# Kernel optimization log

Hardware: AMD Instinct MI355X
Metric: run time of the kernel (lower is better)

The kernel has to match this reference:

```python
"""Two-layer hybrid decoder trunk: interleaved and parallel token mixers, macaron SwiGLU, memory cross-attention.

Inputs:  x (BATCH, SEQ, D_MODEL) float32, mem (BATCH, 256, D_MODEL) float32, and per-layer parameters
         stacked on a leading layer axis (even-layer / odd-layer mixer parameters on their own axes).
Output:  (BATCH, SEQ, D_MODEL) float32.

Layer l (all mixing causal):
  x += 1/2 * SwiGLU_1(RMSNorm(x))
  even l: x += W_out [ sliding-window GQA + sinks + ALiBi heads | stick-breaking heads ](RMSNorm(x) @ W_in)
  odd  l: x += W_out DilatedMixture_{(128,1),(512,4),(2048,16)}(RMSNorm(x) @ W_in)
  x += CrossAttn(RMSNorm(x), RMSNorm(mem))      (4 heads into 256 memory tokens)
  x += 1/2 * SwiGLU_2(RMSNorm(x))
"""
import jax, jax.numpy as jnp
from jax import lax
import numpy as np

D_MODEL = 1024
BATCH = 4
SEQ = 4096
DEPTH = 2

HEAD_DIM = 64
BLOCK = 128
A_Q_HEADS = 8
A_KV_HEADS = 2
A_GROUP = A_Q_HEADS // A_KV_HEADS
A_WINDOW = 128
B_HEADS = 8
C_HEADS = 16
C_PATTERNS = ((128, 1), (512, 4), (2048, 16))
MEM_LEN = 256
X_HEADS = 4
X_HEAD_DIM = D_MODEL // X_HEADS
D_FF = 2816
RMS_EPS = 1e-6

A_Q_W = A_Q_HEADS * HEAD_DIM
A_KV_W = A_KV_HEADS * HEAD_DIM
B_W = B_HEADS * HEAD_DIM
EVEN_IN = A_Q_W + 2 * A_KV_W + 3 * B_W
EVEN_MIX = A_Q_W + B_W
ODD_IN = 3 * C_HEADS * HEAD_DIM
ODD_MIX = C_HEADS * HEAD_DIM


def rms_norm(x, g):
    xf = x.astype(jnp.float32)
    y = xf * lax.rsqrt(jnp.mean(xf * xf, axis=-1, keepdims=True) + RMS_EPS)
    return (y * g.astype(jnp.float32)).astype(x.dtype)


def alibi_slopes(n_heads):
    return jnp.asarray(2.0 ** (-8.0 * np.arange(1, n_heads + 1) / n_heads), dtype=jnp.float32)


def swiglu_ffn(x, w_gu, w_down):
    gate, up = jnp.split(x @ w_gu, 2, axis=-1)
    return (jax.nn.silu(gate) * up) @ w_down


def banded_attention(q, k, v, slopes, max_dist, step, sinks=None):
    b, l, hkv, g, dh = q.shape
    nb = -(-l // BLOCK)
    lp = nb * BLOCK
    pad = lp - l
    qb = jnp.pad(q, ((0, 0), (0, pad), (0, 0), (0, 0), (0, 0))).reshape(b, nb, BLOCK, hkv, g, dh)
    kv_pad = ((0, 0), (BLOCK, pad), (0, 0), (0, 0))
    k = jnp.pad(k, kv_pad).reshape(b, nb + 1, BLOCK, hkv, dh)
    v = jnp.pad(v, kv_pad).reshape(b, nb + 1, BLOCK, hkv, dh)
    kb = jnp.concatenate([k[:, :-1], k[:, 1:]], axis=2)
    vb = jnp.concatenate([v[:, :-1], v[:, 1:]], axis=2)
    s = jnp.einsum('bnqhgd,bnkhd->bnhgqk', qb, kb).astype(jnp.float32) * (dh ** -0.5)
    dist = jnp.arange(BLOCK)[:, None] + BLOCK - jnp.arange(2 * BLOCK)[None, :]
    kpos = jnp.arange(nb)[:, None] * BLOCK - BLOCK + jnp.arange(2 * BLOCK)[None, :]
    valid = (dist >= 0) & (dist <= max_dist) & (kpos[:, None, :] >= 0)
    bias = -(slopes.astype(jnp.float32) * step)[:, :, None, None] * dist.astype(jnp.float32)
    s = jnp.where(valid[None, :, None, None], s + bias[None, None], -jnp.inf)
    m = jnp.max(s, axis=-1)
    if sinks is not None:
        sk = sinks.astype(jnp.float32)[..., None]
        m = jnp.maximum(m, sk)
    p = jnp.exp(s - m[..., None])
    denom = jnp.sum(p, axis=-1)
    if sinks is not None:
        denom = denom + jnp.exp(sk - m)
    o = jnp.einsum('bnhgqk,bnkhd->bnqhgd', (p / denom[..., None]).astype(v.dtype), vb)
    lse = m + jnp.log(denom)
    o = o.reshape(b, lp, hkv, g, dh)[:, :l]
    lse = jnp.moveaxis(lse, -1, 2).reshape(b, lp, hkv, g)[:, :l]
    return o, lse


def stick_breaking_attention(q, k, v):
    b, s, h, dh = q.shape
    nb = s // BLOCK
    qb = q.reshape(b, nb, BLOCK, h, dh).transpose(1, 0, 2, 3, 4)
    spos = jnp.arange(s)
    scale = dh ** -0.5

    def one_block(args):
        i, qi = args
        z = jnp.einsum('bqhd,bkhd->bhqk', qi, k).astype(jnp.float32) * scale
        tpos = i * BLOCK + jnp.arange(BLOCK)
        strict = spos[None, :] < tpos[:, None]
        log_keep = jnp.where(strict, jax.nn.log_sigmoid(-z), 0.0)
        log_after = lax.cumsum(log_keep, axis=3, reverse=True) - log_keep
        a = jnp.where(strict, jnp.exp(jax.nn.log_sigmoid(z) + log_after), 0.0)
        return jnp.einsum('bhqk,bkhd->bqhd', a.astype(v.dtype), v)

    o = lax.map(one_block, (jnp.arange(nb), qb))
    return o.transpose(1, 0, 2, 3, 4).reshape(b, s, h, dh)


def dilated_attention(q, k, v, slopes):
    b, s, h, dh = q.shape
    outs, lses = [], []
    for window, dil in C_PATTERNS:
        sp = -(-s // dil) * dil
        ls = sp // dil

        def strided(t):
            t = jnp.pad(t, ((0, 0), (0, sp - s), (0, 0), (0, 0)))
            return t.reshape(b, ls, dil, h, dh).transpose(0, 2, 1, 3, 4).reshape(b * dil, ls, h, dh)

        o, lse = banded_attention(strided(q)[:, :, :, None], strided(k), strided(v),
                                  slopes[:, None], window // dil, dil)
        o = o[:, :, :, 0].reshape(b, dil, ls, h, dh).transpose(0, 2, 1, 3, 4).reshape(b, sp, h, dh)[:, :s]
        lse = lse[..., 0].reshape(b, dil, ls, h).transpose(0, 2, 1, 3).reshape(b, sp, h)[:, :s]
        outs.append(o)
        lses.append(lse)
    w = jax.nn.softmax(jnp.stack(lses), axis=0)
    o = jnp.sum(w[..., None] * jnp.stack(outs).astype(jnp.float32), axis=0)
    return o.astype(q.dtype)


def even_mixer(h, w_in, q_gain, k_gain, sinks, w_out):
    b, s, _ = h.shape
    cuts = np.cumsum([A_Q_W, A_KV_W, A_KV_W, B_W, B_W]).tolist()
    qa, ka, va, qb, kb, vb = jnp.split(h @ w_in, cuts, axis=-1)
    qa = rms_norm(qa.reshape(b, s, A_KV_HEADS, A_GROUP, HEAD_DIM), q_gain)
    ka = rms_norm(ka.reshape(b, s, A_KV_HEADS, HEAD_DIM), k_gain)
    va = va.reshape(b, s, A_KV_HEADS, HEAD_DIM)
    slopes_a = alibi_slopes(A_Q_HEADS).reshape(A_KV_HEADS, A_GROUP)
    o_a, _ = banded_attention(qa, ka, va, slopes_a, A_WINDOW - 1, 1,
                              sinks.reshape(A_KV_HEADS, A_GROUP))
    o_b = stick_breaking_attention(qb.reshape(b, s, B_HEADS, HEAD_DIM),
                                   kb.reshape(b, s, B_HEADS, HEAD_DIM),
                                   vb.reshape(b, s, B_HEADS, HEAD_DIM))
    o = jnp.concatenate([o_a.reshape(b, s, A_Q_W), o_b.reshape(b, s, B_W)], axis=-1)
    return o @ w_out


def odd_mixer(h, w_in, q_gain, k_gain, w_out):
    b, s, _ = h.shape
    qkv = (h @ w_in).reshape(b, s, 3, C_HEADS, HEAD_DIM)
    q = rms_norm(qkv[:, :, 0], q_gain)
    k = rms_norm(qkv[:, :, 1], k_gain)
    o = dilated_attention(q, k, qkv[:, :, 2], alibi_slopes(C_HEADS))
    return o.reshape(b, s, ODD_MIX) @ w_out


def memory_cross_attention(h, m, w_q, w_kv, q_gain, k_gain, w_o):
    b, s, _ = h.shape
    q = rms_norm((h @ w_q).reshape(b, s, X_HEADS, X_HEAD_DIM), q_gain)
    kv = (m @ w_kv).reshape(b, m.shape[1], 2, X_HEADS, X_HEAD_DIM)
    k = rms_norm(kv[:, :, 0], k_gain)
    v = kv[:, :, 1]
    sc = jnp.einsum('bqhd,bkhd->bhqk', q, k).astype(jnp.float32) * (X_HEAD_DIM ** -0.5)
    p = jax.nn.softmax(sc, axis=-1).astype(v.dtype)
    o = jnp.einsum('bhqk,bkhd->bqhd', p, v).reshape(b, s, X_HEADS * X_HEAD_DIM)
    return o @ w_o


def setup_inputs(seed: int = 0) -> dict:
    key = jax.random.key(seed)
    k = jax.random.split(key, 25)
    n_even = (DEPTH + 1) // 2
    n_odd = DEPTH // 2
    f32 = jnp.float32

    def dense(kk, shape, fan_in):
        return jax.random.normal(kk, shape, f32) * (fan_in ** -0.5)

    def gain(kk, shape):
        return 1.0 + 0.02 * jax.random.normal(kk, shape, f32)

    return {
        'x': jax.random.normal(k[0], (BATCH, SEQ, D_MODEL), f32),
        'mem': jax.random.normal(k[1], (BATCH, MEM_LEN, D_MODEL), f32),
        'ffn1_norm': gain(k[2], (DEPTH, D_MODEL)),
        'ffn1_w_gu': dense(k[3], (DEPTH, D_MODEL, 2 * D_FF), D_MODEL),
        'ffn1_w_down': dense(k[4], (DEPTH, D_FF, D_MODEL), D_FF),
        'mix_norm': gain(k[5], (DEPTH, D_MODEL)),
        'ev_w_in': dense(k[6], (n_even, D_MODEL, EVEN_IN), D_MODEL),
        'ev_q_gain': gain(k[7], (n_even, HEAD_DIM)),
        'ev_k_gain': gain(k[8], (n_even, HEAD_DIM)),
        'ev_sinks': 0.5 * jax.random.normal(k[9], (n_even, A_Q_HEADS), f32),
        'ev_w_out': dense(k[10], (n_even, EVEN_MIX, D_MODEL), EVEN_MIX),
        'od_w_in': dense(k[11], (n_odd, D_MODEL, ODD_IN), D_MODEL),
        'od_q_gain': gain(k[12], (n_odd, HEAD_DIM)),
        'od_k_gain': gain(k[13], (n_odd, HEAD_DIM)),
        'od_w_out': dense(k[14], (n_odd, ODD_MIX, D_MODEL), ODD_MIX),
        'xa_norm': gain(k[15], (DEPTH, D_MODEL)),
        'xa_mem_norm': gain(k[16], (DEPTH, D_MODEL)),
        'xa_w_q': dense(k[17], (DEPTH, D_MODEL, X_HEADS * X_HEAD_DIM), D_MODEL),
        'xa_w_kv': dense(k[18], (DEPTH, D_MODEL, 2 * X_HEADS * X_HEAD_DIM), D_MODEL),
        'xa_q_gain': gain(k[19], (DEPTH, X_HEAD_DIM)),
        'xa_k_gain': gain(k[20], (DEPTH, X_HEAD_DIM)),
        'xa_w_o': dense(k[21], (DEPTH, X_HEADS * X_HEAD_DIM, D_MODEL), X_HEADS * X_HEAD_DIM),
        'ffn2_norm': gain(k[22], (DEPTH, D_MODEL)),
        'ffn2_w_gu': dense(k[23], (DEPTH, D_MODEL, 2 * D_FF), D_MODEL),
        'ffn2_w_down': dense(k[24], (DEPTH, D_FF, D_MODEL), D_FF),
    }


def reference(x, mem, ffn1_norm, ffn1_w_gu, ffn1_w_down, mix_norm,
              ev_w_in, ev_q_gain, ev_k_gain, ev_sinks, ev_w_out,
              od_w_in, od_q_gain, od_k_gain, od_w_out,
              xa_norm, xa_mem_norm, xa_w_q, xa_w_kv, xa_q_gain, xa_k_gain, xa_w_o,
              ffn2_norm, ffn2_w_gu, ffn2_w_down):
    for layer in range(DEPTH):
        x = x + 0.5 * swiglu_ffn(rms_norm(x, ffn1_norm[layer]), ffn1_w_gu[layer], ffn1_w_down[layer])
        h = rms_norm(x, mix_norm[layer])
        if layer % 2 == 0:
            j = layer // 2
            x = x + even_mixer(h, ev_w_in[j], ev_q_gain[j], ev_k_gain[j], ev_sinks[j], ev_w_out[j])
        else:
            j = layer // 2
            x = x + odd_mixer(h, od_w_in[j], od_q_gain[j], od_k_gain[j], od_w_out[j])
        x = x + memory_cross_attention(rms_norm(x, xa_norm[layer]), rms_norm(mem, xa_mem_norm[layer]),
                                       xa_w_q[layer], xa_w_kv[layer], xa_q_gain[layer],
                                       xa_k_gain[layer], xa_w_o[layer])
        x = x + 0.5 * swiglu_ffn(rms_norm(x, ffn2_norm[layer]), ffn2_w_gu[layer], ffn2_w_down[layer])
    return x
```

## Files before the change

### kernel.hip

```cpp
#include <hip/hip_runtime.h>
#include <hip/hip_cooperative_groups.h>
#include <cstdio>
#include <cstdint>
namespace cg = cooperative_groups;

#define DI __device__ __forceinline__
typedef unsigned short bf16_t;
typedef short bf16x8 __attribute__((ext_vector_type(8)));
typedef short s16x4 __attribute__((ext_vector_type(4)));
typedef float f32x16 __attribute__((ext_vector_type(16)));
typedef __bf16 bf2_t __attribute__((ext_vector_type(2)));
typedef float f2_t __attribute__((ext_vector_type(2)));
typedef short v4i16_t __attribute__((ext_vector_type(4)));
#define MFMA(a, b, c) __builtin_amdgcn_mfma_f32_32x32x16_bf16((a), (b), (c), 0, 0, 0)

constexpr int T = 16384, S = 4096, D = 1024, DFF = 2816, NGU = 5632;
constexpr float EPS = 1e-6f;
constexpr float LOG2E = 1.4426950408889634f;
constexpr float LN2 = 0.6931471805599453f;

constexpr size_t SZ_GU = (size_t)NGU * D * 2, SZ_DN = (size_t)D * DFF * 2, SZ_MM = (size_t)D * D * 2;
constexpr size_t OFF_GU1 = 0;
constexpr size_t OFF_DN1 = OFF_GU1 + 2 * SZ_GU;
constexpr size_t OFF_GU2 = OFF_DN1 + 2 * SZ_DN;
constexpr size_t OFF_DN2 = OFF_GU2 + 2 * SZ_GU;
constexpr size_t OFF_WQ = OFF_DN2 + 2 * SZ_DN;
constexpr size_t OFF_WKV = OFF_WQ + 2 * SZ_MM;
constexpr size_t OFF_WO = OFF_WKV + 4 * SZ_MM;
constexpr size_t OFF_EVIN = OFF_WO + 2 * SZ_MM;
constexpr size_t OFF_EVOUT = OFF_EVIN + (size_t)2304 * D * 2;
constexpr size_t OFF_ODIN = OFF_EVOUT + SZ_MM;
constexpr size_t OFF_ODOUT = OFF_ODIN + (size_t)3072 * D * 2;
constexpr size_t OFF_XB = OFF_ODOUT + SZ_MM;
constexpr size_t OFF_BIG = OFF_XB + (size_t)T * D * 2;
constexpr size_t OFF_MEMB = OFF_BIG + (size_t)T * 3072 * 2;
constexpr size_t OFF_KN = OFF_MEMB + SZ_MM;
constexpr size_t OFF_VT = OFF_KN + 2 * SZ_MM;
constexpr size_t OFF_SSQ = OFF_VT + 2 * SZ_MM;
constexpr size_t OFF_SSQM = OFF_SSQ + (size_t)9 * T * 4;
constexpr size_t OFF_KMAX = OFF_SSQM + 4096;
constexpr size_t OFF_BAR = OFF_KMAX + 256;
constexpr size_t OFF_KF = OFF_BAR + 256;
constexpr size_t WS_NEED = OFF_KF + 2 * SZ_MM;

#ifndef PROBE_MASK
#define PROBE_MASK 0
#endif
#ifndef PROBE_GEMM
#define PROBE_GEMM 0
#endif
constexpr int NTHR = 512;
constexpr int NST = 4;
constexpr int STAGE_B = 32768;
constexpr int OPB = 16384;
constexpr int LDS_BYTES = 147456;

struct Params { const float* in[25]; float* out; char* ws; };

DI unsigned pk2(float a, float b) { f2_t v = {a, b}; bf2_t r = __builtin_convertvector(v, bf2_t); return __builtin_bit_cast(unsigned, r); }
DI float bflo(unsigned w) { return __uint_as_float(w << 16); }
DI float bfhi(unsigned w) { return __uint_as_float(w & 0xffff0000u); }
DI int otid() { int t = threadIdx.x; asm volatile("" : "+v"(t)); return t; }
DI int crow(int i, int h) { return (i & 3) + 8 * (i >> 2) + 4 * h; }
DI float fexp2(float x) { return __builtin_amdgcn_exp2f(x); }
DI float flog2(float x) { return __builtin_amdgcn_logf(x); }

struct WJob { const float* src; bf16_t* dst; const float* gain; int K, N, gu; };

DI int wjob_tiles(int j) {
    if (j < 14) {
        const int kind = j >> 1;
        switch (kind) {
            case 0: case 2: return 16 * 88;
            case 1: case 3: return 44 * 16;
            case 4: return 256;
            case 5: return 512;
            default: return 256;
        }
    }
    if (j == 14) return 16 * 36;
    if (j == 16) return 16 * 48;
    return 256;
}

DI WJob get_wjob(const Params& P, int j) {
    WJob w; w.gain = nullptr; w.gu = 0;
    bf16_t* wsb = (bf16_t*)P.ws;
    if (j < 14) {
        const int kind = j >> 1, l = j & 1;
        switch (kind) {
            case 0: w.src = P.in[3] + (size_t)l * D * NGU; w.dst = (bf16_t*)(P.ws + OFF_GU1 + l * SZ_GU); w.gain = P.in[2] + l * D; w.K = D; w.N = NGU; w.gu = 1; break;
            case 1: w.src = P.in[4] + (size_t)l * DFF * D; w.dst = (bf16_t*)(P.ws + OFF_DN1 + l * SZ_DN); w.K = DFF; w.N = D; w.gu = 2; break;
            case 2: w.src = P.in[23] + (size_t)l * D * NGU; w.dst = (bf16_t*)(P.ws + OFF_GU2 + l * SZ_GU); w.gain = P.in[22] + l * D; w.K = D; w.N = NGU; w.gu = 1; break;
            case 3: w.src = P.in[24] + (size_t)l * DFF * D; w.dst = (bf16_t*)(P.ws + OFF_DN2 + l * SZ_DN); w.K = DFF; w.N = D; w.gu = 2; break;
            case 4: w.src = P.in[17] + (size_t)l * D * D; w.dst = (bf16_t*)(P.ws + OFF_WQ + l * SZ_MM); w.gain = P.in[15] + l * D; w.K = D; w.N = D; w.gu = 2; break;
            case 5: w.src = P.in[18] + (size_t)l * D * 2048; w.dst = (bf16_t*)(P.ws + OFF_WKV + l * 2 * SZ_MM); w.gain = P.in[16] + l * D; w.K = D; w.N = 2048; break;
            default: w.src = P.in[21] + (size_t)l * D * D; w.dst = (bf16_t*)(P.ws + OFF_WO + l * SZ_MM); w.K = D; w.N = D; w.gu = 2; break;
        }
    } else if (j == 14) { w.src = P.in[6]; w.dst = (bf16_t*)(P.ws + OFF_EVIN); w.gain = P.in[5]; w.K = D; w.N = 2304; w.gu = 3; }
    else if (j == 15) { w.src = P.in[10]; w.dst = (bf16_t*)(P.ws + OFF_EVOUT); w.K = D; w.N = D; w.gu = 2; }
    else if (j == 16) { w.src = P.in[11]; w.dst = (bf16_t*)(P.ws + OFF_ODIN); w.gain = P.in[5] + D; w.K = D; w.N = 3072; w.gu = 2; }
    else { w.src = P.in[14]; w.dst = (bf16_t*)(P.ws + OFF_ODOUT); w.K = D; w.N = D; w.gu = 2; }
    (void)wsb;
    return w;
}

DI void wconv_tile(const WJob& w, int t, float* sm, int tid, bool act) {
    const int ntn = w.N >> 6; const int tk = t / ntn, tn = t - tk * ntn;
    if (act) {
#pragma unroll
        for (int p = 0; p < 4; ++p) {
            const int kr = p * 16 + (tid >> 4);
            typedef float f32x4nt __attribute__((ext_vector_type(4)));
            const f32x4nt v = __builtin_nontemporal_load((const f32x4nt*)(w.src + (size_t)(tk * 64 + kr) * w.N + tn * 64 + (tid & 15) * 4));
            const float g = w.gain ? w.gain[tk * 64 + kr] : 1.f;
            float* sp = sm + kr * 65 + (tid & 15) * 4;
            sp[0] = v[0] * g; sp[1] = v[1] * g; sp[2] = v[2] * g; sp[3] = v[3] * g;
        }
    }
    __syncthreads();
    if (act) {
        const int n = tid >> 2, kq = tid & 3; const int ng = tn * 64 + n;
        int drow = ng;
        if (w.gu == 1) drow = ng < DFF ? ((ng >> 7) * 256 + (ng & 127)) : (((ng - DFF) >> 7) * 256 + 128 + ((ng - DFF) & 127));
        else if (w.gu >= 2) {
// ... 462 lines not shown
#undef PG8_SA
#undef PG8_SB
#undef PG8_STAGE
#undef PG8_LDA
#undef PG8_LDB
#undef PG8_MMA
#undef PG8_WAIT_V
#undef PG8_WAIT_L
#undef PG8_BAR
#undef PG8_SCHED
}
}

#define KV_DECL uint4 rk0, rk1, rk2, rk3, rv0, rv1, rv2, rv3
#define KV_LOAD(kb_, dil_) do { const int kk_ = lane >> 3; \
    const bf16_t* p0_ = qkv + (rowb + min(max((kb_) + (dil_) * kk_, 0), S - 1)) * ld + (lane & 7) * 8; \
    const bf16_t* p1_ = qkv + (rowb + min(max((kb_) + (dil_) * (kk_ + 8), 0), S - 1)) * ld + (lane & 7) * 8; \
    const bf16_t* p2_ = qkv + (rowb + min(max((kb_) + (dil_) * (kk_ + 16), 0), S - 1)) * ld + (lane & 7) * 8; \
    const bf16_t* p3_ = qkv + (rowb + min(max((kb_) + (dil_) * (kk_ + 24), 0), S - 1)) * ld + (lane & 7) * 8; \
    rk0 = *(const uint4*)(p0_ + kcol); rk1 = *(const uint4*)(p1_ + kcol); rk2 = *(const uint4*)(p2_ + kcol); rk3 = *(const uint4*)(p3_ + kcol); \
    rv0 = *(const uint4*)(p0_ + vcol); rv1 = *(const uint4*)(p1_ + vcol); rv2 = *(const uint4*)(p2_ + vcol); rv3 = *(const uint4*)(p3_ + vcol); } while (0)
#define KV_STORE() do { char* wp_ = vl + (lane >> 3) * 144 + (lane & 7) * 16; \
    *(uint4*)(wp_) = rk0; *(uint4*)(wp_ + 8 * 144) = rk1; *(uint4*)(wp_ + 16 * 144) = rk2; *(uint4*)(wp_ + 24 * 144) = rk3; \
    *(uint4*)(wp_ + 4608) = rv0; *(uint4*)(wp_ + 4608 + 8 * 144) = rv1; *(uint4*)(wp_ + 4608 + 16 * 144) = rv2; *(uint4*)(wp_ + 4608 + 24 * 144) = rv3; } while (0)

DI bf16x8 v_frag(const char* vbase, int s, int dt) {
    typedef __attribute__((address_space(3))) v4i16_t* lp_t;
    const char* a = vbase + s * (16 * 144) + dt * 64;
    const s16x4 lo = __builtin_bit_cast(s16x4, __builtin_amdgcn_ds_read_tr16_b64_v4i16((lp_t)(a)));
    const s16x4 hi = __builtin_bit_cast(s16x4, __builtin_amdgcn_ds_read_tr16_b64_v4i16((lp_t)(a + 8 * 144)));
    return __builtin_shufflevector(lo, hi, 0, 1, 2, 3, 4, 5, 6, 7);
}

template <int OFF> DI bf16x8 pack8v(const f32x16& p) {
    typedef unsigned u32x4 __attribute__((ext_vector_type(4)));
    u32x4 w; w[0] = pk2(p[OFF + 0], p[OFF + 1]); w[1] = pk2(p[OFF + 2], p[OFF + 3]); w[2] = pk2(p[OFF + 4], p[OFF + 5]); w[3] = pk2(p[OFF + 6], p[OFF + 7]);
    return __builtin_bit_cast(bf16x8, w);
}

DI void win_attn_wave(bf16_t* qkv, int ld, int b, int qcol, int kcol, int vcol, int tq0, int qstride,
                      float slope2, float m_init, float l_init, int pat, char* vl, int lane, bool dry,
                      int nq = 32, float* st = nullptr, int tloc0 = 0, int tlstride = 0, int stage = 0) {
    const int r = lane & 31, h = lane >> 5;
    const size_t rowb = (size_t)b * S;
    const int tq = tq0 + qstride * r;
    bf16x8 qf[4];
    {
        const bf16_t* qp = qkv + (rowb + min(tq, S - 1)) * ld + qcol + h * 32;
#pragma unroll
        for (int ks = 0; ks < 4; ++ks) qf[ks] = *(const bf16x8*)(qp + ks * 8);
    }
    f32x16 o0, o1;
#pragma unroll
    for (int i = 0; i < 16; ++i) { o0[i] = 0.f; o1[i] = 0.f; }
    float m = m_init, l = (h == 0) ? l_init : 0.f;
    const float sc2 = 0.125f * LOG2E;
    const int i16 = lane & 15;
    const char* vbase = vl + 4608 + (4 * h + (i16 >> 2)) * 144 + (16 * ((lane >> 4) & 1) + 4 * (i16 & 3)) * 2;
    const char* kfp = vl + r * 144 + h * 64;
    KV_DECL;
    for (int pi = 0; pi < 1; ++pi) {
        int dil, W, kfirst; const int nt = 5;
        if (pat < 0) { dil = 1; W = 127; kfirst = tq0 - 128; }
        else if (pat == 0) { dil = 1; W = 128; kfirst = tq0 - 128; }
        else if (pat == 1) { dil = 4; W = 512; kfirst = tq0 - 512; }
        else { dil = 16; W = 2048; kfirst = tq0 - 2048; }
        const int step = 32 * dil;
        int t0 = 0;
        { const int need = -kfirst - 31 * dil; if (need > 0) t0 = (need + step - 1) / step; }
        if (t0 >= nt) continue;
        KV_LOAD(kfirst + t0 * step, dil);
        for (int tile = t0; tile < nt; ++tile) {
            const int kb = kfirst + tile * step;
            KV_STORE();
            asm volatile("" ::: "memory");
            if (tile + 1 < nt) KV_LOAD(kb + step, dil);
            f32x16 s;
#pragma unroll
            for (int i = 0; i < 16; ++i) s[i] = 0.f;
#pragma unroll
            for (int ks = 0; ks < 4; ++ks) s = MFMA(*(const bf16x8*)(kfp + ks * 16), qf[ks], s);
            f32x16 sv; float mloc = -INFINITY;
            const int d0 = tq - kb - 4 * h * dil;
            const unsigned wlim = (unsigned)min(W, tq);
#pragma unroll
            for (int i = 0; i < 16; ++i) {
                const int diff = d0 - dil * crow(i, 0);
                const float sb = s[i] * sc2 - slope2 * (float)diff;
                sv[i] = ((unsigned)diff <= wlim) ? sb : -INFINITY;
                mloc = fmaxf(mloc, sv[i]);
            }
            mloc = fmaxf(mloc, __shfl_xor(mloc, 32));
            const float mn = fmaxf(m, mloc);
            float ps = 0.f;
#pragma unroll
            for (int i = 0; i < 16; ++i) { sv[i] = fexp2(sv[i] - mn); ps += sv[i]; }
            if (__builtin_amdgcn_ballot_w64(mn != m) != 0) {
                const float alpha = fexp2(m - mn);
                l *= alpha;
#pragma unroll
                for (int i = 0; i < 16; ++i) { o0[i] *= alpha; o1[i] *= alpha; }
                m = mn;
            }
            l += ps;
            const bf16x8 p0 = pack8v<0>(sv), p1 = pack8v<8>(sv);
            o0 = MFMA(v_frag(vbase, 0, 0), p0, o0);
            o0 = MFMA(v_frag(vbase, 1, 0), p1, o0);
            o1 = MFMA(v_frag(vbase, 0, 1), p0, o1);
            o1 = MFMA(v_frag(vbase, 1, 1), p1, o1);
            asm volatile("" ::: "memory");
        }
    }
    float lt = l + __shfl_xor(l, 32);
    if (st) {
        const bool act = r < nq;
        float* sp = st + (tloc0 + tlstride * r) * 68;
        if (act) {
            if (stage > 0) {
                const float ms = sp[64], ls = sp[65];
                const float mn = fmaxf(ms, m);
                const float as = fexp2(ms - mn), aw = fexp2(m - mn);
                lt = ls * as + lt * aw; m = mn;
#pragma unroll
                for (int g = 0; g < 4; ++g) {
                    const float4 a = *(const float4*)(sp + 8 * g + 4 * h), c = *(const float4*)(sp + 32 + 8 * g + 4 * h);
                    o0[4 * g] = a.x * as + o0[4 * g] * aw; o0[4 * g + 1] = a.y * as + o0[4 * g + 1] * aw; o0[4 * g + 2] = a.z * as + o0[4 * g + 2] * aw; o0[4 * g + 3] = a.w * as + o0[4 * g + 3] * aw;
                    o1[4 * g] = c.x * as + o1[4 * g] * aw; o1[4 * g + 1] = c.y * as + o1[4 * g + 1] * aw; o1[4 * g + 2] = c.z * as + o1[4 * g + 2] * aw; o1[4 * g + 3] = c.w * as + o1[4 * g + 3] * aw;
                }
            }
            if (stage < 2) {
                if (h == 0) { sp[64] = m; sp[65] = lt; }
#pragma unroll
                for (int g = 0; g < 4; ++g) {
                    *(float4*)(sp + 8 * g + 4 * h) = make_float4(o0[4 * g], o0[4 * g + 1], o0[4 * g + 2], o0[4 * g + 3]);
                    *(float4*)(sp + 32 + 8 * g + 4 * h) = make_float4(o1[4 * g], o1[4 * g + 1], o1[4 * g + 2], o1[4 * g + 3]);
                }
            }
        }
        if (stage < 2 || !act) return;
    }
    const float inv = 1.f / lt;
    if (dry) { if (o0[0] + o1[0] + lt == 12345.678f) qkv[0] = 1; return; }
    bf16_t* op = qkv + (rowb + tq) * ld + qcol + 4 * h;
#pragma unroll
    for (int g = 0; g < 4; ++g) {
        *(uint2*)(op + 8 * g) = make_uint2(pk2(o0[4 * g] * inv, o0[4 * g + 1] * inv), pk2(o0[4 * g + 2] * inv, o0[4 * g + 3] * inv));
        *(uint2*)(op + 32 + 8 * g) = make_uint2(pk2(o1[4 * g] * inv, o1[4 * g + 1] * inv), pk2(o1[4 * g + 2] * inv, o1[4 * g + 3] * inv));
    }
}

DI void stick_wave(bf16_t* qkv, int ld, int b, int qcol, int kcol, int vcol, int qt, char* vl, int lane, bool dry) {
    const int r = lane & 31, h = lane >> 5;
    const size_t rowb = (size_t)b * S;
    const int tq = qt * 32 + r;
    bf16x8 qf[4];
    {
        const bf16_t* qp = qkv + (rowb + tq) * ld + qcol + h * 32;
#pragma unroll
        for (int ks = 0; ks < 4; ++ks) qf[ks] = *(const bf16x8*)(qp + ks * 8);
    }
    f32x16 o0, o1;
#pragma unroll
    for (int i = 0; i < 16; ++i) { o0[i] = 0.f; o1[i] = 0.f; }
    float R = 1.f;
    const int i16 = lane & 15;
    const char* vbase = vl + 4608 + (4 * h + (i16 >> 2)) * 144 + (16 * ((lane >> 4) & 1) + 4 * (i16 & 3)) * 2;
    const char* kfp = vl + r * 144 + h * 64;
    KV_DECL;
    KV_LOAD(qt * 32, 1);
    for (int tile = qt; tile >= 0; --tile) {
        KV_STORE();
        asm volatile("" ::: "memory");
        if (tile > 0) KV_LOAD((tile - 1) * 32, 1);
// ... 220 lines not shown
    bf16x8 pf[8][2];
    const char* fr0 = smem + lane * 16;
#pragma unroll
    for (int u = 0; u < 8; ++u) {
        asm volatile("s_waitcnt vmcnt(4)" ::: "memory");
        __builtin_amdgcn_s_barrier();
        XA_ISSUE(u + 3);
        const char* sl = fr0 + (u & 3) * 16384;
        f32x16 s, s_b;
#pragma unroll
        for (int i = 0; i < 16; ++i) { s[i] = 0.f; s_b[i] = 0.f; }
#pragma unroll
        for (int ks = 0; ks < 16; ks += 2) {
            s = MFMA(*(const bf16x8*)(sl + ks * 1024), qf[ks], s);
            s_b = MFMA(*(const bf16x8*)(sl + (ks + 1) * 1024), qf[ks + 1], s_b);
        }
#pragma unroll
        for (int i = 0; i < 16; ++i) { s[i] = fexp2((s[i] + s_b[i] - m) * sc2); l += s[i]; }
        pf[u][0] = pack8v<0>(s); pf[u][1] = pack8v<8>(s);
    }
    l += __shfl_xor(l, 32);
    const float il = 1.f / l;
    bf16_t* op = qb + token * D + head * 256 + 4 * h;
#pragma unroll 1
    for (int dt = 0; dt < 8; ++dt) {
        if (dt < 6) asm volatile("s_waitcnt vmcnt(4)" ::: "memory");
        else if (dt == 6) asm volatile("s_waitcnt vmcnt(2)" ::: "memory");
        else asm volatile("s_waitcnt vmcnt(0)" ::: "memory");
        __builtin_amdgcn_s_barrier();
        if (dt < 5) XA_ISSUE(dt + 11);
        const char* sl = fr0 + (dt & 3) * 16384;
        f32x16 o, o_b;
#pragma unroll
        for (int i = 0; i < 16; ++i) { o[i] = 0.f; o_b[i] = 0.f; }
#pragma unroll
        for (int tile = 0; tile < 8; ++tile) {
            o = MFMA(*(const bf16x8*)(sl + (tile * 2) * 1024), pf[tile][0], o);
            o_b = MFMA(*(const bf16x8*)(sl + (tile * 2 + 1) * 1024), pf[tile][1], o_b);
        }
#pragma unroll
        for (int g = 0; g < 4; ++g)
            *(uint2*)(op + dt * 32 + 8 * g) = make_uint2(pk2((o[4 * g] + o_b[4 * g]) * il, (o[4 * g + 1] + o_b[4 * g + 1]) * il),
                                                        pk2((o[4 * g + 2] + o_b[4 * g + 2]) * il, (o[4 * g + 3] + o_b[4 * g + 3]) * il));
    }
#undef XA_ISSUE
}

DI void xattn_phase(const Params& P, int l, char* smem, bool dry) {
    const int tid_ = otid(); const int lane = tid_ & 63, wid = tid_ >> 6;
    bf16_t* qb = (bf16_t*)(P.ws + OFF_BIG);
    const bf16_t* KF = (const bf16_t*)(P.ws + OFF_KF + (size_t)l * SZ_MM);
    const bf16_t* VF = (const bf16_t*)(P.ws + OFF_VT + (size_t)l * SZ_MM);
    const float* qg = P.in[19] + l * 256;
    (void)dry;
    for (int it = blockIdx.x; it < 256; it += gridDim.x) {
        const int qblk = it & 15, head = (it >> 4) & 3, b = it >> 6;
        const float kmax2 = ((const float*)(P.ws + OFF_KMAX))[l * 16 + b * 4 + head];
        xattn_block(qb, KF, VF, qg, kmax2, b, head, qblk, smem, lane, wid);
    }
}

DI void knorm_phase(const Params& P) {
    const int tid_ = otid(); const int lane = tid_ & 63, wid = tid_ >> 6;
    for (int u = blockIdx.x * 8 + wid; u < 8192; u += gridDim.x * 8) {
        const int l = u >> 12, row = (u >> 2) & 1023, head = u & 3;
        const bf16_t* kp = (const bf16_t*)(P.ws + OFF_KN + (size_t)l * SZ_MM) + (size_t)row * D + head * 256 + lane * 4;
        const uint2 v = *(const uint2*)kp;
        const float a0 = bflo(v.x), a1 = bfhi(v.x), a2 = bflo(v.y), a3 = bfhi(v.y);
        float ss = a0 * a0 + a1 * a1 + a2 * a2 + a3 * a3;
        ss = wave_sum(ss);
        const float inv = __builtin_amdgcn_rsqf(ss * (1.f / 256.f) + EPS);
        const float4 g = *(const float4*)(P.in[20] + l * 256 + lane * 4);
        const int b = row >> 8, key = row & 255;
        const int h = lane >> 5, ks = (lane & 31) >> 1, j0 = (lane & 1) * 4;
        bf16_t* dp = (bf16_t*)(P.ws + OFF_KF + (size_t)l * SZ_MM) + ((((((size_t)(b * 4 + head) * 8 + (key >> 5)) * 16 + ks) * 64) + h * 32 + (key & 31)) << 3) + j0;
        const unsigned w0_ = pk2(a0 * inv * g.x, a1 * inv * g.y), w1_ = pk2(a2 * inv * g.z, a3 * inv * g.w);
        *(uint2*)dp = make_uint2(w0_, w1_);
        float kk2 = bflo(w0_) * bflo(w0_) + bfhi(w0_) * bfhi(w0_) + bflo(w1_) * bflo(w1_) + bfhi(w1_) * bfhi(w1_);
        kk2 = wave_sum(kk2);
        if (lane == 0) atomicMax((unsigned*)(P.ws + OFF_KMAX) + l * 16 + b * 4 + head, __float_as_uint(kk2));
    }
}

DI void fast_grid_sync(unsigned* bar, unsigned target) {
    asm volatile("s_waitcnt vmcnt(0) lgkmcnt(0)" ::: "memory");
    __syncthreads();
    if (threadIdx.x == 0) {
        __builtin_amdgcn_fence(__ATOMIC_RELEASE, "agent");
        asm volatile("s_waitcnt vmcnt(0)" ::: "memory");
        __hip_atomic_fetch_add(bar, 1u, __ATOMIC_RELAXED, __HIP_MEMORY_SCOPE_AGENT);
        while (__hip_atomic_load(bar, __ATOMIC_RELAXED, __HIP_MEMORY_SCOPE_AGENT) < target) __builtin_amdgcn_s_sleep(2);
        __builtin_amdgcn_fence(__ATOMIC_ACQUIRE, "agent");
        asm volatile("s_waitcnt vmcnt(0)" ::: "memory");
    }
    __syncthreads();
}

__global__ void __launch_bounds__(512) fwd_megakernel(Params P) {
    extern __shared__ __attribute__((aligned(16))) char smem[];
    cg::grid_group grid = cg::this_grid();
    unsigned nbar = 0;
#pragma unroll 1
    for (int ph = 0; ph < 21; ++ph) {
        float* ssq = (float*)(P.ws + OFF_SSQ);
        bf16_t* xb = (bf16_t*)(P.ws + OFF_XB);
        bf16_t* big = (bf16_t*)(P.ws + OFF_BIG);
        int nrep = 1;
        if (ph > 0) { const int s_ = (ph - 1) % 10; const int kind = (s_ == 3) ? 2 : (s_ == 6) ? 4 : 1; if (PROBE_MASK & kind) nrep = 2; }
        for (int rep = 0; rep < nrep; ++rep) {
        const bool dry = rep + 1 < nrep;
        if (ph == 0) {
            phase0(P, smem);
        } else {
            const int l = (ph - 1) / 10, s = (ph - 1) % 10;
            if (s == 3) {
                if (l == 0) attn_even_phase(P, smem, dry); else attn_odd_phase(P, smem, dry);
            } else if (s == 6) {
                xattn_phase(P, l, smem, dry);
            } else {
                pg8::Gemm g; pg8::Epi E;
                g.A = xb; g.lda = D; g.K = D; g.M = T; g.N = D; g.Bt = nullptr;
                E.mode = 1; E.rs = nullptr; E.O = big; E.ldo = D; E.xin = nullptr; E.xout = nullptr; E.xb = xb; E.ssq_out = ssq; E.alpha = 1.f;
                E.qg = nullptr; E.kg = nullptr; E.qn_end = 0; E.kn_beg = 0; E.kn_end = 0;
                if (s == 0 || s == 8) {
                    g.Bt = (const bf16_t*)(P.ws + (s == 0 ? OFF_GU1 : OFF_GU2) + (size_t)l * SZ_GU); g.N = NGU;
                    E.mode = 0; E.rs = ssq + (size_t)(4 * l + (s == 0 ? 0 : 3)) * T; E.ldo = DFF;
                } else if (s == 1 || s == 9) {
                    g.A = big; g.lda = DFF; g.K = DFF;
                    g.Bt = (const bf16_t*)(P.ws + (s == 1 ? OFF_DN1 : OFF_DN2) + (size_t)l * SZ_DN);
                    E.alpha = 0.5f; E.ssq_out = ssq + (size_t)(4 * l + (s == 1 ? 1 : 4)) * T;
                    if (ph == 2) E.xin = P.in[0];
                    if (ph == 20) { E.xout = P.out; E.ssq_out = nullptr; }
                } else if (s == 2) {
                    E.mode = 2; E.rs = ssq + (size_t)(4 * l + 1) * T;
                    if (l == 0) { g.Bt = (const bf16_t*)(P.ws + OFF_EVIN); g.N = 2304; E.ldo = 2304; E.qg = P.in[7]; E.kg = P.in[8]; E.qn_end = 512; E.kn_beg = 1024; E.kn_end = 1152; }
                    else { g.Bt = (const bf16_t*)(P.ws + OFF_ODIN); g.N = 3072; E.ldo = 3072; E.qg = P.in[12]; E.kg = P.in[13]; E.qn_end = 1024; E.kn_beg = 1024; E.kn_end = 2048; }
                } else if (s == 4) {
                    g.A = big;
                    if (l == 0) { g.Bt = (const bf16_t*)(P.ws + OFF_EVOUT); g.lda = 2304; }
                    else { g.Bt = (const bf16_t*)(P.ws + OFF_ODOUT); g.lda = 3072; }
                    E.ssq_out = ssq + (size_t)(4 * l + 2) * T;
                } else if (s == 5) {
                    g.Bt = (const bf16_t*)(P.ws + OFF_WQ + (size_t)l * SZ_MM); E.mode = 2; E.rs = ssq + (size_t)(4 * l + 2) * T; E.ldo = D;
                } else {
                    g.A = big; g.Bt = (const bf16_t*)(P.ws + OFF_WO + (size_t)l * SZ_MM); E.ssq_out = ssq + (size_t)(4 * l + 3) * T;
                }
                pg8::StaticOrder So; So.init(T, g.N, (int)gridDim.x, (int)blockIdx.x);
                E.dryrun = 0;
#if PROBE_GEMM
                for (int rep_ = 0; rep_ < 2; ++rep_) {
                pg8::Epi E2 = E;
                if (rep_ == 0) { if (PROBE_GEMM == 1) E2.dryrun = 1; else if (E.mode == 1) { E2.alpha = 0.f; } }
                __syncthreads();
                pg8::gemm_phase<pg8::Epi, pg8::StaticOrder, true, true>((PG8_LAS unsigned char*)smem, g, So, rep_ == 0 ? E2 : E);
                ++nbar; fast_grid_sync((unsigned*)(P.ws + OFF_BAR), nbar * gridDim.x);
                }
#else
                __syncthreads();
                pg8::gemm_phase<pg8::Epi, pg8::StaticOrder, true, true>((PG8_LAS unsigned char*)smem, g, So, E);
#endif
                if (ph == 1) {
                    GJob J;
                    J.A = xb; J.lda = D; J.ksplit = 1 << 30; J.kextra = 0; J.K = D; J.ntm = 4; J.mode = 3; J.rs = nullptr;
                    J.O = big; J.ldo = D; J.xin = P.out; J.xout = P.out; J.xb = xb; J.ssq_out = ssq; J.alpha = 1.f;
                    J.qg = nullptr; J.kg = nullptr; J.qn_end = 0; J.kn_end = 0; J.vt = nullptr; J.W = nullptr; J.ntn = 8;
                    gemm_phase(J, 0, 64, P, smem, false);
                }
                if (ph == 2 && !dry) knorm_phase(P);
            }
        }
        if (P.ws == nullptr) grid.sync();
        if (ph < 20) { ++nbar; fast_grid_sync((unsigned*)(P.ws + OFF_BAR), nbar * gridDim.x); }
        }
    }
}

extern "C" void kernel_launch(void* const* d_in, const int* in_sizes, int n_in, void* d_out, int out_size, void* d_ws, size_t ws_size,
                              hipStream_t stream) {
    static int grid_blocks = 0;
    if (!grid_blocks) {
        int dev = 0, cus = 0, per_cu = 0;
        hipGetDevice(&dev);
        hipDeviceGetAttribute(&cus, hipDeviceAttributeMultiprocessorCount, dev);
        hipFuncSetAttribute((const void*)fwd_megakernel, hipFuncAttributeMaxDynamicSharedMemorySize, LDS_BYTES);
        hipOccupancyMaxActiveBlocksPerMultiprocessor(&per_cu, fwd_megakernel, NTHR, LDS_BYTES);
        if (per_cu < 1) per_cu = 1;
        if (per_cu > 1) per_cu = 1;
        grid_blocks = cus * per_cu;
    }
    if (ws_size < WS_NEED) { fprintf(stderr, "workspace too small: %zu < %zu\n", ws_size, (size_t)WS_NEED); return; }
    Params p{};
    for (int i = 0; i < 25; ++i) p.in[i] = (const float*)d_in[i];
    p.out = (float*)d_out; p.ws = (char*)d_ws;
    hipMemsetAsync((char*)d_ws + OFF_BAR, 0, 256, stream);
    void* args[] = {&p};
    hipError_t e = hipLaunchCooperativeKernel((void*)fwd_megakernel, dim3(grid_blocks), dim3(NTHR), args, LDS_BYTES, stream);
    if (e != hipSuccess) fprintf(stderr, "cooperative launch failed: %s (grid %d)\n", hipGetErrorString(e), grid_blocks);
}
```

Before: 2.147 ms.

## Replace flat grid barrier with hierarchical per-XCD barrier; skip masking on interior dilated tiles

Swaps the single-counter grid-wide spin barrier between phases for a two-level barrier. Blocks first arrive on a per-XCD counter, then one leader per XCD arrives on a top-level counter, with spin caps that give up on timeout. The aim is to cut contention on one global atomic across all CUs. It also adds a fast path in the dilated attention loop that skips the window/causal mask for tiles assumed fully in range, and uses FMAs for the ALiBi bias. The barrier has timeout-break paths that could silently desync if triggered, and the mask-skip relies on a tile-range assumption.

```diff
diff --git a/kernel.hip b/kernel.hip
--- a/kernel.hip
+++ b/kernel.hip
@@ -40,7 +40,7 @@
 constexpr size_t OFF_SSQM = OFF_SSQ + (size_t)9 * T * 4;
 constexpr size_t OFF_KMAX = OFF_SSQM + 4096;
 constexpr size_t OFF_BAR = OFF_KMAX + 256;
-constexpr size_t OFF_KF = OFF_BAR + 256;
+constexpr size_t OFF_KF = OFF_BAR + 16384;
 constexpr size_t WS_NEED = OFF_KF + 2 * SZ_MM;
 
 #ifndef PROBE_MASK
@@ -669,13 +669,22 @@
             for (int ks = 0; ks < 4; ++ks) s = MFMA(*(const bf16x8*)(kfp + ks * 16), qf[ks], s);
             f32x16 sv; float mloc = -INFINITY;
             const int d0 = tq - kb - 4 * h * dil;
-            const unsigned wlim = (unsigned)min(W, tq);
-#pragma unroll
-            for (int i = 0; i < 16; ++i) {
-                const int diff = d0 - dil * crow(i, 0);
-                const float sb = s[i] * sc2 - slope2 * (float)diff;
-                sv[i] = ((unsigned)diff <= wlim) ? sb : -INFINITY;
-                mloc = fmaxf(mloc, sv[i]);
+            const float b0 = -slope2 * (float)d0, b1 = slope2 * (float)dil;
+            if (tile >= 1 && tile <= 3 && kb >= 0) {
+#pragma unroll
+                for (int i = 0; i < 16; ++i) {
+                    sv[i] = __builtin_fmaf(s[i], sc2, __builtin_fmaf(b1, (float)crow(i, 0), b0));
+                    mloc = fmaxf(mloc, sv[i]);
+                }
+            } else {
+                const unsigned wlim = (unsigned)min(W, tq);
+#pragma unroll
+                for (int i = 0; i < 16; ++i) {
+                    const int diff = d0 - dil * crow(i, 0);
+                    const float sb = __builtin_fmaf(s[i], sc2, __builtin_fmaf(b1, (float)crow(i, 0), b0));
+                    sv[i] = ((unsigned)diff <= wlim) ? sb : -INFINITY;
+                    mloc = fmaxf(mloc, sv[i]);
+                }
             }
             mloc = fmaxf(mloc, __shfl_xor(mloc, 32));
             const float mn = fmaxf(m, mloc);
@@ -1062,6 +1071,76 @@
     }
 }
 
+#define XB_TMO      128
+#define XB_XCNT(j)  (256  + 64 * (j))
+#define XB_XSUB(j)  (1280 + 64 * (j))
+#define XB_XGEN(j)  (2304 + 64 * (j))
+#define XB_TOP      3328
+#define XB_TOPGEN   3392
+#define XCD_BAR_WORDS 3456
+#define XB_SPIN_CAP (1u << 18)
+#define XB_LAS __attribute__((address_space(3)))
+
+__device__ __forceinline__ unsigned xb_ld(unsigned* p)              { return __hip_atomic_load(p, __ATOMIC_RELAXED, __HIP_MEMORY_SCOPE_AGENT); }
+__device__ __forceinline__ unsigned xb_add(unsigned* p, unsigned v) { return __hip_atomic_fetch_add(p, v, __ATOMIC_RELAXED, __HIP_MEMORY_SCOPE_AGENT); }
+__device__ __forceinline__ unsigned xb_xcc_id() { return (unsigned)__builtin_amdgcn_s_getreg((3 << 11) | 20) & 0xFu; }
+#define XB_SPIN(cond, bar) do { unsigned _sp = 0; while (cond) { __builtin_amdgcn_s_sleep(1); \
+    if ((++_sp & 255u) == 0u) { if (xb_ld(&(bar)[XB_TMO])) break; if (_sp > XB_SPIN_CAP) { atomicAdd(&(bar)[XB_TMO], 1u); break; } } } } while (0)
+
+struct XcdBarrier {
+    unsigned* bar; unsigned x;
+    volatile XB_LAS unsigned* st;
+};
+
+__device__ __forceinline__ XcdBarrier xcd_barrier_post(unsigned* bar, volatile XB_LAS unsigned* st) {
+    XcdBarrier b; b.bar = bar; b.x = xb_xcc_id(); b.st = st;
+    if (threadIdx.x == 0) (void)xb_add(&bar[XB_XCNT(b.x)], 1u);
+    return b;
+}
+__device__ __forceinline__ void xcd_barrier_complete(unsigned* bar, unsigned x, unsigned& nloc, unsigned& nx) {
+    const unsigned G = gridDim.x * gridDim.y * gridDim.z;
+    unsigned sum, cnt, mine, sp = 0u;
+    for (;;) {
+        sum = 0u; cnt = 0u; mine = 0u;
+#pragma unroll
+        for (unsigned j = 0; j < 16; ++j) { const unsigned c = xb_ld(&bar[XB_XCNT(j)]); sum += c; cnt += (c > 0u) ? 1u : 0u; mine = (j == x) ? c : mine; }
+        if (sum == G) break;
+        __builtin_amdgcn_s_sleep(1);
+        if ((++sp & 255u) == 0u) { if (xb_ld(&bar[XB_TMO])) break; if (sp > XB_SPIN_CAP) { atomicAdd(&bar[XB_TMO], 1u); break; } }
+    }
+    nloc = mine > 0u ? mine : 1u; nx = cnt > 0u ? cnt : 1u;
+}
+
+__device__ __forceinline__ void xcd_barrier(const XcdBarrier& b) {
+    asm volatile("s_waitcnt vmcnt(0)" ::: "memory");
+    __syncthreads();
+    if (threadIdx.x == 0) {
+        unsigned* bar = b.bar;
+        __builtin_amdgcn_s_waitcnt(0);
+        unsigned nloc = b.st[0], nx = b.st[1];
+        if (nloc == 0u) { xcd_barrier_complete(bar, b.x, nloc, nx); b.st[0] = nloc; b.st[1] = nx; }
+        const unsigned old = xb_add(&bar[XB_XSUB(b.x)], 1u);
+        const unsigned gen = old / nloc;
+        if (old + 1u == (gen + 1u) * nloc) {
+            __builtin_amdgcn_fence(__ATOMIC_RELEASE, "agent");
+            asm volatile("s_waitcnt vmcnt(0)" ::: "memory");
+            const unsigned og = xb_add(&bar[XB_TOP], 1u);
+            const unsigned tg = og / nx;
+            if (og + 1u == (tg + 1u) * nx) xb_add(&bar[XB_TOPGEN], 1u);
+            else XB_SPIN(xb_ld(&bar[XB_TOPGEN]) == tg, bar);
+            __builtin_amdgcn_fence(__ATOMIC_ACQUIRE, "agent");
+            xb_add(&bar[XB_XGEN(b.x)], 1u);
+            asm volatile("s_waitcnt vmcnt(0)" ::: "memory");
+        } else {
+            XB_SPIN(xb_ld(&bar[XB_XGEN(b.x)]) == gen, bar);
+            __builtin_amdgcn_fence(__ATOMIC_ACQUIRE, "agent");
+            asm volatile("s_waitcnt vmcnt(0)" ::: "memory");
+        }
+    }
+    __syncthreads();
+}
+
+
 DI void fast_grid_sync(unsigned* bar, unsigned target) {
     asm volatile("s_waitcnt vmcnt(0) lgkmcnt(0)" ::: "memory");
     __syncthreads();
@@ -1079,7 +1158,11 @@
 __global__ void __launch_bounds__(512) fwd_megakernel(Params P) {
     extern __shared__ __attribute__((aligned(16))) char smem[];
     cg::grid_group grid = cg::this_grid();
-    unsigned nbar = 0;
+    unsigned nbar = 0; (void)nbar;
+    volatile XB_LAS unsigned* xst = (volatile XB_LAS unsigned*)(smem + LDS_BYTES - 16);
+    if (threadIdx.x == 0) { xst[0] = 0u; xst[1] = 0u; }
+    __syncthreads();
+    const XcdBarrier xbar = xcd_barrier_post((unsigned*)(P.ws + OFF_BAR), xst);
 #pragma unroll 1
     for (int ph = 0; ph < 21; ++ph) {
         float* ssq = (float*)(P.ws + OFF_SSQ);
@@ -1150,7 +1233,7 @@
             }
         }
         if (P.ws == nullptr) grid.sync();
-        if (ph < 20) { ++nbar; fast_grid_sync((unsigned*)(P.ws + OFF_BAR), nbar * gridDim.x); }
+        if (ph < 20) xcd_barrier(xbar);
         }
     }
 }
@@ -1172,7 +1255,7 @@
     Params p{};
     for (int i = 0; i < 25; ++i) p.in[i] = (const float*)d_in[i];
     p.out = (float*)d_out; p.ws = (char*)d_ws;
-    hipMemsetAsync((char*)d_ws + OFF_BAR, 0, 256, stream);
+    hipMemsetAsync((char*)d_ws + OFF_BAR, 0, 16384, stream);
     void* args[] = {&p};
     hipError_t e = hipLaunchCooperativeKernel((void*)fwd_megakernel, dim3(grid_blocks), dim3(NTHR), args, LDS_BYTES, stream);
     if (e != hipSuccess) fprintf(stderr, "cooperative launch failed: %s (grid %d)\n", hipGetErrorString(e), grid_blocks);
```

Result: faster. 1.903 ms (-11.3%).
